# Performance work log

Measured on AMD Instinct MI355X. Metric: run time of the kernel, lower is better.

## Reference

```python
"""Two consecutive layers of a hybrid bidirectional encoder trunk.

Layer 0 (even): pre-RMSNorm -> ONE combined input projection whose columns are split into
  (A) multi-head latent attention: low-rank q latent and kv latent (each RMS-normed), per-head
      up-projections, decoupled rotary key shared by all heads, QK-norm, dense bidirectional
  (B) grouped-query attention with per-head QK-norm and 2-D axial rotary positions over the
      token grid (row = t // GRID_W, col = t % GRID_W), dense bidirectional
  both swept in 128-query blocks; head outputs concatenated -> ONE output projection -> residual.
Layer 1 (odd): pre-RMSNorm -> (C) windowed grouped-query attention (each token sees the
  tokens within +-128 of it) with a learned per-head sink logit, QK-norm and partial rotary
  (first quarter of each head's dims), computed in banded blocks -> output projection -> residual.
Every layer: pre-RMSNorm -> dense squared-ReLU MLP (hidden 4 * D_MODEL) -> residual.
Input x: (BATCH, SEQ, D_MODEL) float32. Output: (BATCH, SEQ, D_MODEL).
"""
import jax, jax.numpy as jnp
from jax import lax

D_MODEL = 2048
BATCH = 2
SEQ = 8192
DEPTH = 2

GRID_W = 64
Q_BLOCK = 128
NORM_EPS = 1e-6
ROPE_THETA = 500000.0
AXIAL_THETA = 10000.0
MLA_HEADS = 8
MLA_Q_LORA = 512
MLA_KV_LORA = 256
MLA_NOPE_DIM = 128
MLA_ROPE_DIM = 64
MLA_QK_DIM = MLA_NOPE_DIM + MLA_ROPE_DIM
MLA_V_DIM = 128
GQA_HEADS = 8
GQA_KV_HEADS = 2
GQA_HEAD_DIM = 128
SWA_HEADS = 32
SWA_KV_HEADS = 4
SWA_HEAD_DIM = 64
SWA_WINDOW = 128
SWA_ROT_DIM = SWA_HEAD_DIM // 4
D_FF = 4 * D_MODEL
EVEN_IN = MLA_Q_LORA + MLA_KV_LORA + MLA_ROPE_DIM + (GQA_HEADS + 2 * GQA_KV_HEADS) * GQA_HEAD_DIM
EVEN_OUT = MLA_HEADS * MLA_V_DIM + GQA_HEADS * GQA_HEAD_DIM
ODD_IN = (SWA_HEADS + 2 * SWA_KV_HEADS) * SWA_HEAD_DIM
ODD_OUT = SWA_HEADS * SWA_HEAD_DIM
N_EVEN = (DEPTH + 1) // 2
N_ODD = DEPTH // 2


def rms_norm(x, gain):
    xf = x.astype(jnp.float32)
    y = xf * lax.rsqrt(jnp.mean(xf * xf, axis=-1, keepdims=True) + NORM_EPS)
    return (y * gain.astype(jnp.float32)).astype(x.dtype)


def rope_table(pos, dim, theta):
    inv = jnp.float32(theta) ** (-jnp.arange(0, dim, 2, dtype=jnp.float32) / dim)
    ang = pos.astype(jnp.float32)[:, None] * inv[None, :]
    return jnp.cos(ang), jnp.sin(ang)


def apply_rope(x, cos, sin):
    half = x.shape[-1] // 2
    c = cos[None, :, None, :].astype(x.dtype)
    s = sin[None, :, None, :].astype(x.dtype)
    x1 = x[..., :half]
    x2 = x[..., half:]
    return jnp.concatenate([x1 * c - x2 * s, x2 * c + x1 * s], axis=-1)


def dense_block_attention(q, k, v, scale):
    B, S, Hq, dk = q.shape
    Hkv = k.shape[2]
    G = Hq // Hkv
    dv = v.shape[-1]
    nb = S // Q_BLOCK
    qb = jnp.swapaxes(q.reshape(B, nb, Q_BLOCK, Hkv, G, dk), 0, 1)

    def one_block(qblk):
        s = jnp.einsum('bqhgd,bkhd->bhgqk', qblk, k, preferred_element_type=jnp.float32) * scale
        p = jax.nn.softmax(s, axis=-1).astype(v.dtype)
        return jnp.einsum('bhgqk,bkhd->bqhgd', p, v)

    o = lax.map(one_block, qb)
    return jnp.swapaxes(o, 0, 1).reshape(B, S, Hq, dv)


def banded_window_attention(q, k, v, sink, scale):
    B, S, Hq, d = q.shape
    Hkv = k.shape[2]
    G = Hq // Hkv
    nb = S // Q_BLOCK
    span = Q_BLOCK + 2 * SWA_WINDOW
    pad = ((0, 0), (SWA_WINDOW, SWA_WINDOW), (0, 0), (0, 0))
    kp = jnp.pad(k, pad)
    vp = jnp.pad(v, pad)
    qb = jnp.swapaxes(q.reshape(B, nb, Q_BLOCK, Hkv, G, d), 0, 1)
    sink_b = sink.astype(jnp.float32).reshape(1, Hkv, G, 1, 1)
    offs_q = jnp.arange(Q_BLOCK)
    offs_k = jnp.arange(span) - SWA_WINDOW

    def one_block(args):
        i, qblk = args
        start = i * Q_BLOCK
        kblk = lax.dynamic_slice_in_dim(kp, start, span, axis=1)
        vblk = lax.dynamic_slice_in_dim(vp, start, span, axis=1)
        q_pos = start + offs_q
        k_pos = start + offs_k
        valid = (jnp.abs(q_pos[:, None] - k_pos[None, :]) <= SWA_WINDOW) & ((k_pos >= 0) & (k_pos < S))[None, :]
        s = jnp.einsum('bqhgd,bkhd->bhgqk', qblk, kblk, preferred_element_type=jnp.float32) * scale
        s = jnp.where(valid, s, -jnp.inf)
        m = jnp.maximum(jnp.max(s, axis=-1, keepdims=True), sink_b)
        p = jnp.exp(s - m)
        denom = jnp.sum(p, axis=-1, keepdims=True) + jnp.exp(sink_b - m)
        p = (p / denom).astype(v.dtype)
        return jnp.einsum('bhgqk,bkhd->bqhgd', p, vblk)

    o = lax.map(one_block, (jnp.arange(nb), qb))
    return jnp.swapaxes(o, 0, 1).reshape(B, S, Hq, d)


def even_mixer(h, w_in, q_lat_norm, kv_lat_norm, w_uq, w_ukv, q_norm, k_nope_norm, k_rope_norm,
               g_q_norm, g_k_norm, w_out, mla_cos, mla_sin, row_cos, row_sin, col_cos, col_sin):
    B, S, _ = h.shape
    proj = h @ w_in
    o1 = MLA_Q_LORA
    o2 = o1 + MLA_KV_LORA
    o3 = o2 + MLA_ROPE_DIM
    o4 = o3 + GQA_HEADS * GQA_HEAD_DIM
    o5 = o4 + GQA_KV_HEADS * GQA_HEAD_DIM
    c_q = proj[..., :o1]
    c_kv = proj[..., o1:o2]
    k_rope = proj[..., o2:o3]
    q_g = proj[..., o3:o4].reshape(B, S, GQA_HEADS, GQA_HEAD_DIM)
    k_g = proj[..., o4:o5].reshape(B, S, GQA_KV_HEADS, GQA_HEAD_DIM)
    v_g = proj[..., o5:].reshape(B, S, GQA_KV_HEADS, GQA_HEAD_DIM)

    q_a = (rms_norm(c_q, q_lat_norm) @ w_uq).reshape(B, S, MLA_HEADS, MLA_QK_DIM)
    q_a = rms_norm(q_a, q_norm)
    q_a = jnp.concatenate([q_a[..., :MLA_NOPE_DIM], apply_rope(q_a[..., MLA_NOPE_DIM:], mla_cos, mla_sin)], axis=-1)
    kv = (rms_norm(c_kv, kv_lat_norm) @ w_ukv).reshape(B, S, MLA_HEADS, MLA_NOPE_DIM + MLA_V_DIM)
    k_nope = rms_norm(kv[..., :MLA_NOPE_DIM], k_nope_norm)
    v_a = kv[..., MLA_NOPE_DIM:]
    k_r = apply_rope(rms_norm(k_rope, k_rope_norm)[:, :, None, :], mla_cos, mla_sin)
    k_a = jnp.concatenate([k_nope, jnp.broadcast_to(k_r, (B, S, MLA_HEADS, MLA_ROPE_DIM))], axis=-1)
    o_a = dense_block_attention(q_a, k_a, v_a, MLA_QK_DIM ** -0.5)

    half = GQA_HEAD_DIM // 2
    def axial(t):
        return jnp.concatenate([apply_rope(t[..., :half], row_cos, row_sin), apply_rope(t[..., half:], col_cos, col_sin)], axis=-1)
    q_g = axial(rms_norm(q_g, g_q_norm))
    k_g = axial(rms_norm(k_g, g_k_norm))
    o_g = dense_block_attention(q_g, k_g, v_g, GQA_HEAD_DIM ** -0.5)

    merged = jnp.concatenate([o_a.reshape(B, S, -1), o_g.reshape(B, S, -1)], axis=-1)
    return merged @ w_out


def odd_mixer(h, w_qkv, q_norm, k_norm, sink, w_out, swa_cos, swa_sin):
    B, S, _ = h.shape
    qkv = h @ w_qkv
    nq = SWA_HEADS * SWA_HEAD_DIM
    nk = SWA_KV_HEADS * SWA_HEAD_DIM
    q = rms_norm(qkv[..., :nq].reshape(B, S, SWA_HEADS, SWA_HEAD_DIM), q_norm)
    k = rms_norm(qkv[..., nq:nq + nk].reshape(B, S, SWA_KV_HEADS, SWA_HEAD_DIM), k_norm)
    v = qkv[..., nq + nk:].reshape(B, S, SWA_KV_HEADS, SWA_HEAD_DIM)
    q = jnp.concatenate([apply_rope(q[..., :SWA_ROT_DIM], swa_cos, swa_sin), q[..., SWA_ROT_DIM:]], axis=-1)
    k = jnp.concatenate([apply_rope(k[..., :SWA_ROT_DIM], swa_cos, swa_sin), k[..., SWA_ROT_DIM:]], axis=-1)
    o = banded_window_attention(q, k, v, sink, SWA_HEAD_DIM ** -0.5)
    return o.reshape(B, S, -1) @ w_out


def squared_relu_mlp(x, gain, w_up, w_down):
    h = rms_norm(x, gain) @ w_up
    return jnp.square(jax.nn.relu(h)) @ w_down


def _dense(k, shape):
    return jax.random.normal(k, shape, jnp.float32) * (shape[-2] ** -0.5)


def _gain(k, shape):
    return 1.0 + 0.02 * jax.random.normal(k, shape, jnp.float32)


def setup_inputs(seed: int = 0) -> dict:
    key = jax.random.key(seed)
    ks = jax.random.split(key, 22)
    return {
        'x': jax.random.normal(ks[0], (BATCH, SEQ, D_MODEL), jnp.float32),
        'even_norm': _gain(ks[1], (N_EVEN, D_MODEL)),
        'even_w_in': _dense(ks[2], (N_EVEN, D_MODEL, EVEN_IN)),
        'mla_q_lat_norm': _gain(ks[3], (N_EVEN, MLA_Q_LORA)),
        'mla_kv_lat_norm': _gain(ks[4], (N_EVEN, MLA_KV_LORA)),
        'mla_w_uq': _dense(ks[5], (N_EVEN, MLA_Q_LORA, MLA_HEADS * MLA_QK_DIM)),
        'mla_w_ukv': _dense(ks[6], (N_EVEN, MLA_KV_LORA, MLA_HEADS * (MLA_NOPE_DIM + MLA_V_DIM))),
        'mla_q_norm': _gain(ks[7], (N_EVEN, MLA_QK_DIM)),
        'mla_k_nope_norm': _gain(ks[8], (N_EVEN, MLA_NOPE_DIM)),
        'mla_k_rope_norm': _gain(ks[9], (N_EVEN, MLA_ROPE_DIM)),
        'gqa_q_norm': _gain(ks[10], (N_EVEN, GQA_HEAD_DIM)),
        'gqa_k_norm': _gain(ks[11], (N_EVEN, GQA_HEAD_DIM)),
        'even_w_out': _dense(ks[12], (N_EVEN, EVEN_OUT, D_MODEL)),
        'odd_norm': _gain(ks[13], (N_ODD, D_MODEL)),
        'odd_w_qkv': _dense(ks[14], (N_ODD, D_MODEL, ODD_IN)),
        'swa_q_norm': _gain(ks[15], (N_ODD, SWA_HEAD_DIM)),
        'swa_k_norm': _gain(ks[16], (N_ODD, SWA_HEAD_DIM)),
        'swa_sink': jax.random.normal(ks[17], (N_ODD, SWA_HEADS), jnp.float32),
        'odd_w_out': _dense(ks[18], (N_ODD, ODD_OUT, D_MODEL)),
        'mlp_norm': _gain(ks[19], (DEPTH, D_MODEL)),
        'mlp_w_up': _dense(ks[20], (DEPTH, D_MODEL, D_FF)),
        'mlp_w_down': _dense(ks[21], (DEPTH, D_FF, D_MODEL)),
    }


def reference(x, even_norm, even_w_in, mla_q_lat_norm, mla_kv_lat_norm, mla_w_uq, mla_w_ukv,
              mla_q_norm, mla_k_nope_norm, mla_k_rope_norm, gqa_q_norm, gqa_k_norm, even_w_out,
              odd_norm, odd_w_qkv, swa_q_norm, swa_k_norm, swa_sink, odd_w_out,
              mlp_norm, mlp_w_up, mlp_w_down):
    B, S, _ = x.shape
    rows = S // GRID_W
    pos = jnp.arange(S)
    row_pos = jnp.repeat(jnp.arange(rows), GRID_W)
    col_pos = jnp.tile(jnp.arange(GRID_W), rows)
    mla_cos, mla_sin = rope_table(pos, MLA_ROPE_DIM, ROPE_THETA)
    row_cos, row_sin = rope_table(row_pos, GQA_HEAD_DIM // 2, AXIAL_THETA)
    col_cos, col_sin = rope_table(col_pos, GQA_HEAD_DIM // 2, AXIAL_THETA)
    swa_cos, swa_sin = rope_table(pos, SWA_ROT_DIM, ROPE_THETA)
    for layer in range(DEPTH):
        i = layer // 2
        if layer % 2 == 0:
            x = x + even_mixer(rms_norm(x, even_norm[i]), even_w_in[i], mla_q_lat_norm[i], mla_kv_lat_norm[i],
                               mla_w_uq[i], mla_w_ukv[i], mla_q_norm[i], mla_k_nope_norm[i], mla_k_rope_norm[i],
                               gqa_q_norm[i], gqa_k_norm[i], even_w_out[i],
                               mla_cos, mla_sin, row_cos, row_sin, col_cos, col_sin)
        else:
            x = x + odd_mixer(rms_norm(x, odd_norm[i]), odd_w_qkv[i], swa_q_norm[i], swa_k_norm[i],
                              swa_sink[i], odd_w_out[i], swa_cos, swa_sin)
        x = x + squared_relu_mlp(x, mlp_norm[layer], mlp_w_up[layer], mlp_w_down[layer])
    return x
```

## Files before the change

kernel.hip:

```cpp
#include <hip/hip_runtime.h>
#include <hip/hip_cooperative_groups.h>
#include <cstdio>
#include <cstdint>
#include <cmath>
#include <cstring>
namespace cg = cooperative_groups;

namespace pg8 {
#define PG8_LAS __attribute__((address_space(3)))
typedef unsigned short bf16_t;
typedef short bf16x8 __attribute__((ext_vector_type(8)));
typedef float f32x4 __attribute__((ext_vector_type(4)));
typedef unsigned u32x4 __attribute__((ext_vector_type(4)));
constexpr int BM = 256, BK = 64, HALF = 128, HTB = HALF * BK * 2  , STAGE_BYTES = 8 * HTB, NXCD = 8, WGM = 8;

__host__ __device__ __forceinline__ int lds_byte(int r, int c) { const int st = (r >> 4) * 2 + (c >> 5), rr = r & 15, cc = c & 31, ob = rr * 64 + cc * 2; return st * 1024 + (ob ^ (((ob >> 9) & 1) << 5)); }
__host__ __device__ __forceinline__ void stage_rc(int b, int& R, int& C) { const int st = b / 1024, sb = b % 1024, swz = sb ^ (((sb >> 9) & 1) << 5); R = (st >> 1) * 16 + swz / 64; C = (st & 1) * 32 + (swz % 64) / 2; }
__host__ __device__ __forceinline__ int perm32(int rho) { const int n = rho >> 4, i = rho & 15; return 8 * (i >> 2) + 4 * n + (i & 3); }

struct Unit { int pm, pn; };
struct Gemm { const bf16_t* A; const bf16_t* Bt; int M, N, K; };

struct StaticOrder {
    int nM, nN, nwg, G, c;
// ... 278 lines not shown
template <int NCB> __device__ __forceinline__ void pv_all(f32x16* o, int vb, bf16x8 pa0, bf16x8 pa1, bf16x8 pa2, bf16x8 pa3) {
  pv_one<0, NCB>(o[0], vb, pa0, pa1, pa2, pa3); pv_one<1, NCB>(o[1], vb, pa0, pa1, pa2, pa3);
  if constexpr (NCB == 4) { pv_one<2, NCB>(o[2], vb, pa0, pa1, pa2, pa3); pv_one<3, NCB>(o[3], vb, pa0, pa1, pa2, pa3); }
}

template <int DK, int DV, bool SWA, bool TWO>
__device__ __forceinline__ void attn_unit(const bf16* __restrict__ Qrow, const bf16* __restrict__ Kh, const bf16* __restrict__ Vh, bf16* __restrict__ Ow, const int ldo,
                                          const int kstart, const int NT, const int qpos, const int seq, const int win,
                                          const float m_init, const float l_init, const float C, const float thr_raw, char* lds) {
  constexpr int NCB = DV / 32, SHM_V = KVBLK * DV * 2, SHM_K = KVBLK * DK * 2, KCH = DK / 8, VCH = DV / 8, NKC = DK / 64, NVC = DV / 64;
  int tid = threadIdx.x; asm volatile("" : "+v"(tid));
  const int wid = tid >> 6, lane = tid & 63, r32 = lane & 31, hi = lane >> 5;
  char* V_lds = lds; char* K_lds = lds + 2 * SHM_V;
  float* ws = (float*)(lds + 2 * SHM_V + 2 * SHM_K) + wid * 64; float* li_l = ws; float* al_l = ws + 32;
  float m_reg = m_init, l_reg = l_init; f32x16 o[NCB]; bf16x8 qr[DK / 16];
#pragma unroll
  for (int d = 0; d < NCB; ++d) o[d] = f32x16{};
#pragma unroll
  for (int d0 = 0; d0 < DK / 16; ++d0) qr[d0] = *reinterpret_cast<const bf16x8*>(Qrow + d0 * 16 + hi * 8);
  unsigned koff[NKC], voff[NVC]; int kdst[NKC], vdst[NVC], krow0 = 0;
#pragma unroll
  for (int i = 0; i < NKC; ++i) { const int c = tid + 512 * i, row = c / KCH, col = (c % KCH) * 8; koff[i] = (unsigned)(row * DK + col) * 2u; kdst[i] = kswz<DK>(row, col * 2); if (i == 0) krow0 = row; }
#pragma unroll
  for (int i = 0; i < NVC; ++i) { const int c = tid + 512 * i, row = c / VCH, col = (c % VCH) * 8; voff[i] = (unsigned)(row * DV + col) * 2u; vdst[i] = v_st<NCB>(row, col); }
  const int vb0 = (int)(uintptr_t)V_lds + v_rd_base(lane);
  int kb[4];
#pragma unroll
  for (int e = 0; e < 4; ++e) kb[e] = kswz<DK>(r32, (e * 16 + hi * 8) * 2);
  bf16x8 ks[NKC], vs[NVC];
#define SLOAD(k0) do { if constexpr (SWA) { static_assert(!SWA || (NKC == 1 && NVC == 1 && DK == DV), "SWA path: one chunk per thread"); \
      const int kr_ = min(max((k0) + krow0, 0), seq - 1) - krow0; const char* Kt = (const char*)Kh + (long)kr_ * (DK * 2); const char* Vt = (const char*)Vh + (long)kr_ * (DV * 2); \
      vs[0] = *reinterpret_cast<const bf16x8*>(Vt + voff[0]); ks[0] = *reinterpret_cast<const bf16x8*>(Kt + koff[0]); } \
    else { const char* Kt = (const char*)Kh + (long)(k0) * (DK * 2); const char* Vt = (const char*)Vh + (long)(k0) * (DV * 2); \
      _Pragma("unroll") for (int i = 0; i < NVC; ++i) vs[i] = *reinterpret_cast<const bf16x8*>(Vt + voff[i]); \
      _Pragma("unroll") for (int i = 0; i < NKC; ++i) ks[i] = *reinterpret_cast<const bf16x8*>(Kt + koff[i]); } } while (0)
#define SWRITE(b) do { _Pragma("unroll") for (int i = 0; i < NVC; ++i) *(bf16x8*)(V_lds + (b) * SHM_V + vdst[i]) = vs[i]; \
    _Pragma("unroll") for (int i = 0; i < NKC; ++i) *(bf16x8*)(K_lds + (b) * SHM_K + kdst[i]) = ks[i]; } while (0)
#define SWAIT() asm volatile("s_waitcnt vmcnt(0)" ::: "memory")
#define RESC(a) do { if (__any((a) < 1.f)) { if (hi == 0) al_l[r32] = (a); asm volatile("s_waitcnt lgkmcnt(0)" ::: "memory"); \
    _Pragma("unroll") for (int d = 0; d < NCB; ++d) _Pragma("unroll") for (int r = 0; r < 16; ++r) o[d][r] *= al_l[crow(r, hi)]; } } while (0)
#define MASK(P0, P1, k0) do { if constexpr (SWA) { const int kb = (k0) + 4 * hi; \
    _Pragma("unroll") for (int r = 0; r < 16; ++r) { const int kv = kb + (r & 3) + 8 * (r >> 2); const int dq = qpos - kv; \
      if (!(dq <= win && dq >= -win && kv >= 0 && kv < seq)) P0[r] = -INFINITY; \
      const int kv2 = kv + 32, dq2 = qpos - kv2; if (!(dq2 <= win && dq2 >= -win && kv2 >= 0 && kv2 < seq)) P1[r] = -INFINITY; } } } while (0)
  f32x16 pA0, pA1, pB0, pB1; float mnA, mnB, alA, alB; bf16x8 pa0, pa1, pa2, pa3;
  if constexpr (TWO) {
  SLOAD(kstart); SWAIT(); SWRITE(0); __syncthreads();
  qkt<DK>(pA0, pA1, K_lds, kb, qr); MASK(pA0, pA1, kstart); partialSM(pA0, pA1, m_reg, mnA, alA, C, thr_raw);
  SLOAD(kstart + KVBLK);
  SWAIT(); SWRITE(1); __syncthreads();
  for (int j = 1; j + 1 < NT; j += 2) {
    SBAR(); qkt<DK>(pB0, pB1, K_lds + SHM_K, kb, qr);
    finishSM(pA0, pA1, alA, l_reg, pa0, pa1, pa2, pa3); SBAR();
    SLOAD(kstart + (j + 1) * KVBLK); SBAR();
    pv_all<NCB>(o, vb0, pa0, pa1, pa2, pa3); MASK(pB0, pB1, kstart + j * KVBLK); partialSM(pB0, pB1, m_reg, mnB, alB, C, thr_raw);
    __syncthreads(); SWAIT(); SWRITE(0);
    RESC(alB); __syncthreads();
    SBAR(); qkt<DK>(pA0, pA1, K_lds, kb, qr);
    finishSM(pB0, pB1, alB, l_reg, pa0, pa1, pa2, pa3); SBAR();
    SLOAD(kstart + (j + 2) * KVBLK); SBAR();
    pv_all<NCB>(o, vb0 + SHM_V, pa0, pa1, pa2, pa3); MASK(pA0, pA1, kstart + (j + 1) * KVBLK); partialSM(pA0, pA1, m_reg, mnA, alA, C, thr_raw);
    __syncthreads(); SWAIT(); SWRITE(1);
    RESC(alA); __syncthreads();
  }
  SBAR(); qkt<DK>(pB0, pB1, K_lds + SHM_K, kb, qr);
  finishSM(pA0, pA1, alA, l_reg, pa0, pa1, pa2, pa3); SBAR();
  pv_all<NCB>(o, vb0, pa0, pa1, pa2, pa3); MASK(pB0, pB1, kstart + (NT - 1) * KVBLK); partialSM(pB0, pB1, m_reg, mnB, alB, C, thr_raw);
  RESC(alB);
  finishSM(pB0, pB1, alB, l_reg, pa0, pa1, pa2, pa3); SBAR();
  pv_all<NCB>(o, vb0 + SHM_V, pa0, pa1, pa2, pa3);
  } else {
    SLOAD(kstart); SWAIT(); SWRITE(0); __syncthreads();
    for (int j = 0; j < NT; ++j) {
      const int bsel = j & 1;
      if (j + 1 < NT) SLOAD(kstart + (j + 1) * KVBLK);
      SBAR(); qkt<DK>(pA0, pA1, K_lds + bsel * SHM_K, kb, qr); MASK(pA0, pA1, kstart + j * KVBLK); partialSM(pA0, pA1, m_reg, mnA, alA, C, thr_raw);
      RESC(alA);
      finishSM(pA0, pA1, alA, l_reg, pa0, pa1, pa2, pa3); SBAR();
      pv_all<NCB>(o, vb0 + bsel * SHM_V, pa0, pa1, pa2, pa3);
      if (j + 1 < NT) { SWAIT(); SWRITE(bsel ^ 1); }
      __syncthreads();
    }
  }
  if (hi == 0) li_l[r32] = l_reg; asm volatile("s_waitcnt lgkmcnt(0)" ::: "memory");
  float rli[16];
#pragma unroll
  for (int r = 0; r < 16; ++r) rli[r] = __builtin_amdgcn_rcpf(li_l[crow(r, hi)]);
  __syncthreads();
  { bf16* stg = (bf16*)lds + wid * (QBLK * DV);
#pragma unroll
    for (int r = 0; r < 16; ++r) { const int orow = crow(r, hi);
#pragma unroll
      for (int d0 = 0; d0 < NCB; ++d0) stg[orow * DV + d0 * 32 + r32] = (bf16)(cvtpk(o[d0][r] * rli[r], 0.f) & 0xffffu); }
    asm volatile("s_waitcnt lgkmcnt(0)" ::: "memory");
#pragma unroll
    for (int i = 0; i < (QBLK * VCH) / 64; ++i) { const int idx = i * 64 + lane, row = idx / VCH, ch = idx % VCH;
      const u32x4 v = *(const u32x4*)(stg + row * DV + ch * 8); *(u32x4*)(Ow + (long)row * ldo + ch * 8) = v; } }
  __syncthreads();
#undef SLOAD
#undef SWRITE
#undef SWAIT
#undef RESC
#undef MASK
}
#undef SBAR
}

#define LAS __attribute__((address_space(3)))
typedef unsigned short bf16;
typedef unsigned v4u __attribute__((ext_vector_type(4)));
typedef unsigned v2u __attribute__((ext_vector_type(2)));
typedef float f32x4 __attribute__((ext_vector_type(4)));
typedef float f32x2 __attribute__((ext_vector_type(2)));
constexpr int NWAVES = 8;
constexpr int BATCH = 2, SEQ = 8192, T = BATCH * SEQ, DM = 2048, DFF = 8192;
constexpr int EVEN_IN = 2368, EVEN_IN_P = 2560, ODD_IN = 2560;
constexpr float EPS = 1e-6f;
constexpr size_t MiB = 1u << 20;
constexpr size_t WS_WIN = 1 * MiB, WS_WUQ = 11 * MiB, WS_WUKV = 13 * MiB, WS_WOE = 14 * MiB, WS_WUP = 22 * MiB, WS_WDN = 54 * MiB;
constexpr size_t WS_WQKV = 1 * MiB, WS_WOO = 14 * MiB;
constexpr size_t WS_TMLA = 86 * MiB, WS_TAX = 88 * MiB, WS_TSWA = 92 * MiB;
constexpr size_t WS_XN = 93 * MiB;
constexpr size_t WS_MRG = WS_XN;
constexpr size_t AB = 157 * MiB;
constexpr size_t WS_U = AB;
constexpr size_t WS_PROJ = AB, WS_KVR = AB, WS_QAR = AB + 80 * MiB, WS_CQN = AB + 128 * MiB, WS_CKVN = AB + 144 * MiB, WS_KR = AB + 152 * MiB, WS_QG = AB + 154 * MiB,
                 WS_KG = AB + 186 * MiB, WS_VG = AB + 194 * MiB, WS_QA = AB + 202 * MiB, WS_KA = AB + 250 * MiB, WS_VA = AB + 298 * MiB;
constexpr size_t WS_SQ = AB + 80 * MiB, WS_SK = AB + 144 * MiB, WS_SV = AB + 152 * MiB;
constexpr size_t WS_END = AB + 330 * MiB;
static_assert(WS_END <= 512 * MiB && WS_U + 256 * MiB <= 512 * MiB, "workspace map");
#ifdef PROBE_NOLDS
constexpr int LDS_BYTES = 0;
#else
constexpr int LDS_BYTES = 131072 + 1024;
#endif

__device__ __forceinline__ unsigned cvtpk2(float lo, float hi) { unsigned r; asm volatile("v_cvt_pk_bf16_f32 %0, %1, %2" : "=v"(r) : "v"(lo), "v"(hi)); return r; }
__device__ __forceinline__ float bflo(unsigned w) { return __uint_as_float(w << 16); }
__device__ __forceinline__ float bfhi(unsigned w) { return __uint_as_float(w & 0xffff0000u); }
__device__ __forceinline__ void ld8(const bf16* p, float (&v)[8]) { const v4u w = *(const v4u*)p; v[0] = bflo(w.x); v[1] = bfhi(w.x); v[2] = bflo(w.y); v[3] = bfhi(w.y); v[4] = bflo(w.z); v[5] = bfhi(w.z); v[6] = bflo(w.w); v[7] = bfhi(w.w); }
__device__ __forceinline__ void st8(bf16* p, const float (&v)[8]) { v4u w; w.x = cvtpk2(v[0], v[1]); w.y = cvtpk2(v[2], v[3]); w.z = cvtpk2(v[4], v[5]); w.w = cvtpk2(v[6], v[7]); *(v4u*)p = w; }
__device__ __forceinline__ void ld4(const bf16* p, float (&v)[4]) { const v2u w = *(const v2u*)p; v[0] = bflo(w.x); v[1] = bfhi(w.x); v[2] = bflo(w.y); v[3] = bfhi(w.y); }
__device__ __forceinline__ void st4(bf16* p, const float (&v)[4]) { v2u w; w.x = cvtpk2(v[0], v[1]); w.y = cvtpk2(v[2], v[3]); *(v2u*)p = w; }
template <int W> __device__ __forceinline__ float grp_sum(float v) {
#pragma unroll
  for (int o = 1; o < W; o <<= 1) v += __shfl_xor(v, o);
  return v;
}
__device__ __forceinline__ float sumsq8(const float (&v)[8]) { float s = 0.f;
#pragma unroll
  for (int j = 0; j < 8; ++j) s += v[j] * v[j];
  return s; }

struct Args {
  const float* in[22]; float* out; unsigned char* ws;
  float inv_mla[32], inv_ax[32], inv_swa[8];
};

struct Ctx { int lane, wave, gw, NGW, G, vcu; unsigned char* ws; };

__device__ __forceinline__ void transpose_item(const float* W, int K, int N, bf16* WT, LAS float* scr, int item, int lane) {
  const int nblk = N / 32, kb = item / nblk, nb = item % nblk, k0 = 64 * kb, n0 = 32 * nb;
#pragma unroll 8
  for (int i = 0; i < 32; ++i) { const int kk = 2 * i + (lane >> 5); scr[kk * 33 + (lane & 31)] = W[(size_t)(k0 + kk) * N + n0 + (lane & 31)]; }
  asm volatile("s_waitcnt lgkmcnt(0)" ::: "memory");
  const int c = lane & 7;
#pragma unroll
  for (int j = 0; j < 4; ++j) { const int n = (lane >> 3) + 8 * j; const LAS float* s = scr + (8 * c) * 33 + n;
    v4u o; o.x = cvtpk2(s[0 * 33], s[1 * 33]); o.y = cvtpk2(s[2 * 33], s[3 * 33]); o.z = cvtpk2(s[4 * 33], s[5 * 33]); o.w = cvtpk2(s[6 * 33], s[7 * 33]);
    *(v4u*)(WT + (size_t)(n0 + n) * K + k0 + 8 * c) = o; }
  asm volatile("s_waitcnt lgkmcnt(0)" ::: "memory");
}
__device__ __forceinline__ void rms_row(const float* xrow, const float* gain, bf16* orow, int lane) {
  f32x4 v[8]; float s = 0.f;
#pragma unroll
  for (int j = 0; j < 8; ++j) { v[j] = *((const f32x4*)xrow + lane + 64 * j); s += (v[j].x * v[j].x + v[j].y * v[j].y) + (v[j].z * v[j].z + v[j].w * v[j].w); }
  const float rstd = 1.0f / sqrtf(grp_sum<64>(s) * (1.f / DM) + EPS);
#pragma unroll
  for (int j = 0; j < 8; ++j) { const f32x4 g = *((const f32x4*)gain + lane + 64 * j); v2u w; w.x = cvtpk2(v[j].x * rstd * g.x, v[j].y * rstd * g.y); w.y = cvtpk2(v[j].z * rstd * g.z, v[j].w * rstd * g.w);
    *((v2u*)orow + lane + 64 * j) = w; }
}
__device__ __forceinline__ void norm_phase(const Ctx& c, const float* x, const float* gain, bf16* xn) {
  for (int m = c.gw; m < T; m += c.NGW) rms_row(x + (size_t)m * DM, gain, xn + (size_t)m * DM, c.lane);
}
__device__ __forceinline__ f32x2 sincos_rev(float ang) {
  double fr = (double)ang * 0.15915494309189533577; fr -= rint(fr); const float f = (float)fr;
  return (f32x2){__builtin_amdgcn_cosf(f), __builtin_amdgcn_sinf(f)};
}

__device__ __forceinline__ void prologue(const Ctx& c, const Args& a, LAS unsigned char* lds) {
  LAS float* scr = (LAS float*)(lds + c.wave * 16384);
  unsigned char* ws = c.ws;
  int base = 0;
#define DO_W(inidx, K_, N_, off, srcoff) do { const int items = ((K_) / 64) * ((N_) / 32); const float* W = a.in[inidx] + (srcoff); bf16* WT = (bf16*)(ws + (off)); \
    const int first = (c.gw - (base % c.NGW) + c.NGW) % c.NGW; \
    for (int it = first; it < items; it += c.NGW) transpose_item(W, (K_), (N_), WT, scr, it, c.lane); \
    base += items; } while (0)
  DO_W(2, DM, EVEN_IN, WS_WIN, 0); DO_W(5, 512, 1536, WS_WUQ, 0); DO_W(6, 256, 2048, WS_WUKV, 0); DO_W(12, DM, DM, WS_WOE, 0);
  DO_W(20, DM, DFF, WS_WUP, 0); DO_W(21, DFF, DM, WS_WDN, 0);
#undef DO_W
  { v4u* z = (v4u*)((bf16*)(ws + WS_WIN) + (size_t)EVEN_IN * DM); const int n16 = (EVEN_IN_P - EVEN_IN) * DM / 8;
    for (int i = c.gw * 64 + c.lane; i < n16; i += c.NGW * 64) z[i] = (v4u){0u, 0u, 0u, 0u}; }
  { f32x2* tm = (f32x2*)(ws + WS_TMLA); f32x2* ta = (f32x2*)(ws + WS_TAX); f32x2* tsw = (f32x2*)(ws + WS_TSWA);
    const int gt = c.gw * 64 + c.lane, NT_ = c.NGW * 64;
    for (int i = gt; i < SEQ * 32; i += NT_) { const int s = i >> 5, f = i & 31; tm[i] = sincos_rev((float)s * a.inv_mla[f]); }
    for (int i = gt; i < SEQ * 64; i += NT_) { const int s = i >> 6, f = i & 63; const int pos = (f < 32) ? (s >> 6) : (s & 63); ta[i] = sincos_rev((float)pos * a.inv_ax[f & 31]); }
    for (int i = gt; i < SEQ * 8; i += NT_) { const int s = i >> 3, f = i & 7; tsw[i] = sincos_rev((float)s * a.inv_swa[f]); } }
  norm_phase(c, a.in[0], a.in[1], (bf16*)(ws + WS_XN));
}

__device__ __forceinline__ void convert_layer1(const Ctx& c, const Args& a, LAS unsigned char* lds) {
  LAS float* scr = (LAS float*)(lds + c.wave * 16384);
  unsigned char* ws = c.ws;
  int base = 0;
#define DO_W(inidx, K_, N_, off, srcoff) do { const int items = ((K_) / 64) * ((N_) / 32); const float* W = a.in[inidx] + (srcoff); bf16* WT = (bf16*)(ws + (off)); \
    const int first = (c.gw - (base % c.NGW) + c.NGW) % c.NGW; \
    for (int it = first; it < items; it += c.NGW) transpose_item(W, (K_), (N_), WT, scr, it, c.lane); \
    base += items; } while (0)
  DO_W(14, DM, ODD_IN, WS_WQKV, 0); DO_W(18, DM, DM, WS_WOO, 0); DO_W(20, DM, DFF, WS_WUP, (size_t)DM * DFF); DO_W(21, DFF, DM, WS_WDN, (size_t)DM * DFF);
#undef DO_W
}
__device__ __forceinline__ void post_proj(const Ctx& c, const Args& a) {
  unsigned char* ws = c.ws; const int l = c.lane;
  const bf16* PROJ = (const bf16*)(ws + WS_PROJ);
  bf16* CQN = (bf16*)(ws + WS_CQN); bf16* CKVN = (bf16*)(ws + WS_CKVN); bf16* KR = (bf16*)(ws + WS_KR);
  bf16* QG = (bf16*)(ws + WS_QG); bf16* KG = (bf16*)(ws + WS_KG); bf16* VG = (bf16*)(ws + WS_VG);
  const f32x2* tm = (const f32x2*)(ws + WS_TMLA); const f32x2* ta = (const f32x2*)(ws + WS_TAX);
  const float* g_qlat = a.in[3]; const float* g_kvlat = a.in[4]; const float* g_krope = a.in[9]; const float* g_gq = a.in[10]; const float* g_gk = a.in[11];
  for (int t = c.gw; t < T; t += c.NGW) {
    const int b = t / SEQ, s = t % SEQ; const bf16* pr = PROJ + (size_t)t * EVEN_IN_P;
    float v[8], o[8];
    { ld8(pr + 8 * l, v); const float rstd = 1.0f / sqrtf(grp_sum<64>(sumsq8(v)) * (1.f / 512) + EPS);
#pragma unroll
      for (int j = 0; j < 8; ++j) o[j] = v[j] * rstd * g_qlat[8 * l + j];
      st8(CQN + (size_t)t * 512 + 8 * l, o); }
    { const bool act = l < 40; if (act) ld8(pr + 512 + 8 * l, v); else {
#pragma unroll
        for (int j = 0; j < 8; ++j) v[j] = 0.f; }
      float ss = grp_sum<8>(sumsq8(v)); const float ss8 = ss; ss += __shfl_xor(ss, 8); ss += __shfl_xor(ss, 16);
      if (l < 32) { const float rstd = 1.0f / sqrtf(ss * (1.f / 256) + EPS);
#pragma unroll
        for (int j = 0; j < 8; ++j) o[j] = v[j] * rstd * g_kvlat[8 * l + j];
        st8(CKVN + (size_t)t * 256 + 8 * l, o); }
      const int lr = l & 7; const float rstd8 = 1.0f / sqrtf(ss8 * (1.f / 64) + EPS); float nv[8], pv_[8];
#pragma unroll
      for (int j = 0; j < 8; ++j) nv[j] = v[j] * rstd8 * g_krope[(8 * lr + j) & 63];
#pragma unroll
      for (int j = 0; j < 8; ++j) pv_[j] = __shfl_xor(nv[j], 4);
      if (l >= 32 && l < 40) {
#pragma unroll
        for (int j = 0; j < 8; ++j) { const f32x2 cs = tm[s * 32 + 8 * (lr & 3) + j]; o[j] = (lr & 4) ? (nv[j] * cs.x + pv_[j] * cs.y) : (nv[j] * cs.x - pv_[j] * cs.y); }
        st8(KR + (size_t)t * 64 + 8 * lr, o); } }
#pragma unroll
    for (int pass = 0; pass < 3; ++pass) {
      const int hl = l >> 4, ll = l & 15;
      ld8(pr + 832 + pass * 512 + 8 * l, v);
      const float rstd = 1.0f / sqrtf(grp_sum<16>(sumsq8(v)) * (1.f / 128) + EPS);
      const float* g = (pass < 2) ? g_gq : g_gk; float nv[8], pv_[8];
#pragma unroll
      for (int j = 0; j < 8; ++j) nv[j] = v[j] * rstd * g[8 * ll + j];
#pragma unroll
      for (int j = 0; j < 8; ++j) pv_[j] = __shfl_xor(nv[j], 4);
#pragma unroll
      for (int j = 0; j < 8; ++j) { const f32x2 cs = ta[s * 64 + ((ll & 8) ? 32 : 0) + 8 * (ll & 3) + j]; o[j] = (ll & 4) ? (nv[j] * cs.x + pv_[j] * cs.y) : (nv[j] * cs.x - pv_[j] * cs.y); }
      if (pass < 2) st8(QG + ((size_t)(b * 8 + pass * 4 + hl) * SEQ + s) * 128 + 8 * ll, o);
      else if (hl < 2) st8(KG + ((size_t)(b * 2 + hl) * SEQ + s) * 128 + 8 * ll, o);
      else st8(VG + ((size_t)(b * 2 + (hl - 2)) * SEQ + s) * 128 + 8 * ll, v);
    }
  }
}
__device__ __forceinline__ void post_mla(const Ctx& c, const Args& a) {
  unsigned char* ws = c.ws; const int l = c.lane, hl = l >> 4, ll = l & 15;
  const bf16* QAR = (const bf16*)(ws + WS_QAR); const bf16* KVR = (const bf16*)(ws + WS_KVR); const bf16* KR = (const bf16*)(ws + WS_KR);
  bf16* QA = (bf16*)(ws + WS_QA); bf16* KA = (bf16*)(ws + WS_KA); bf16* VA = (bf16*)(ws + WS_VA);
  const f32x2* tm = (const f32x2*)(ws + WS_TMLA);
  const float* g_q = a.in[7]; const float* g_kn = a.in[8];
  for (int t = c.gw; t < T; t += c.NGW) {
    const int b = t / SEQ, s = t % SEQ;
#pragma unroll
    for (int pass = 0; pass < 2; ++pass) {
      const int h = pass * 4 + hl;
      {
        const bf16* q = QAR + (size_t)t * 1536 + h * 192; float v[8], r[4], o[8], ro[4];
        ld8(q + 8 * ll, v); ld4(q + 128 + 4 * ll, r);
        float ss = sumsq8(v) + (r[0] * r[0] + r[1] * r[1]) + (r[2] * r[2] + r[3] * r[3]);
        const float rstd = 1.0f / sqrtf(grp_sum<16>(ss) * (1.f / 192) + EPS);
#pragma unroll
        for (int j = 0; j < 8; ++j) o[j] = v[j] * rstd * g_q[8 * ll + j];
        float nr[4], pr_[4];
#pragma unroll
        for (int j = 0; j < 4; ++j) nr[j] = r[j] * rstd * g_q[128 + 4 * ll + j];
#pragma unroll
        for (int j = 0; j < 4; ++j) pr_[j] = __shfl_xor(nr[j], 8);
#pragma unroll
        for (int j = 0; j < 4; ++j) { const f32x2 cs = tm[s * 32 + 4 * (ll & 7) + j]; ro[j] = (ll & 8) ? (nr[j] * cs.x + pr_[j] * cs.y) : (nr[j] * cs.x - pr_[j] * cs.y); }
        bf16* qo = QA + ((size_t)(b * 8 + h) * SEQ + s) * 192; st8(qo + 8 * ll, o); st4(qo + 128 + 4 * ll, ro); }
      {
        const bf16* kv = KVR + (size_t)t * 2048 + h * 256; float v[8], o[8];
        ld8(kv + 8 * ll, v);
        const float rstd = 1.0f / sqrtf(grp_sum<16>(sumsq8(v)) * (1.f / 128) + EPS);
#pragma unroll
        for (int j = 0; j < 8; ++j) o[j] = v[j] * rstd * g_kn[8 * ll + j];
        bf16* ko = KA + ((size_t)(b * 8 + h) * SEQ + s) * 192; st8(ko + 8 * ll, o);
        *(v2u*)(ko + 128 + 4 * ll) = *(const v2u*)(KR + (size_t)t * 64 + 4 * ll);
        *(v4u*)(VA + ((size_t)(b * 8 + h) * SEQ + s) * 128 + 8 * ll) = *(const v4u*)(kv + 128 + 8 * ll); }
    }
  }
}
__device__ __forceinline__ void post_qkv(const Ctx& c, const Args& a) {
  unsigned char* ws = c.ws; const int l = c.lane, hl = l >> 3, ll = l & 7;
  const bf16* QKV = (const bf16*)(ws + WS_PROJ);
  bf16* SQ = (bf16*)(ws + WS_SQ); bf16* SK = (bf16*)(ws + WS_SK); bf16* SV = (bf16*)(ws + WS_SV);
  const f32x2* tsw = (const f32x2*)(ws + WS_TSWA);
  const float* g_q = a.in[15]; const float* g_k = a.in[16];
  for (int t = c.gw; t < T; t += c.NGW) {
    const int b = t / SEQ, s = t % SEQ; const bf16* pr = QKV + (size_t)t * ODD_IN;
#pragma unroll
    for (int pass = 0; pass < 5; ++pass) {
      float v[8], o[8], nv[8], pv_[8];
      ld8(pr + pass * 512 + 8 * l, v);
      const float rstd = 1.0f / sqrtf(grp_sum<8>(sumsq8(v)) * (1.f / 64) + EPS);
      const float* g = (pass < 4) ? g_q : g_k;
#pragma unroll
      for (int j = 0; j < 8; ++j) nv[j] = v[j] * rstd * g[8 * ll + j];
#pragma unroll
      for (int j = 0; j < 8; ++j) pv_[j] = __shfl_xor(nv[j], 1);
#pragma unroll
      for (int j = 0; j < 8; ++j) { const f32x2 cs = tsw[s * 8 + j]; o[j] = (ll >= 2) ? nv[j] : ((ll & 1) ? (nv[j] * cs.x + pv_[j] * cs.y) : (nv[j] * cs.x - pv_[j] * cs.y)); }
      if (pass < 4) st8(SQ + ((size_t)(b * 32 + pass * 8 + hl) * SEQ + s) * 64 + 8 * ll, o);
      else if (hl < 4) st8(SK + ((size_t)(b * 4 + hl) * SEQ + s) * 64 + 8 * ll, o);
      else st8(SV + ((size_t)(b * 4 + (hl - 4)) * SEQ + s) * 64 + 8 * ll, v);
    }
  }
}

#ifdef NO_GEMM
#define GEMM_PHASE(EPI_T, epi, Aoff, Boff, N_, K_) do { (void)(epi); } while (0)
#else
#define GEMM_PHASE(EPI_T, epi, Aoff, Boff, N_, K_) do { \
    pg8::Gemm g_{(const pg8::bf16_t*)(ws + (Aoff)), (const pg8::bf16_t*)(ws + (Boff)), T, (N_), (K_)}; pg8::StaticOrder S_; S_.init(T, (N_), c.G, (int)blockIdx.x); \
    pg8::gemm_phase<EPI_T, pg8::StaticOrder, true, true>(ldsl, g_, S_, (epi)); } while (0)
#endif

__global__ void __launch_bounds__(NWAVES * 64, 2) fwd_megakernel(Args a) {
  extern __shared__ __attribute__((aligned(16))) unsigned char lds[];
#ifdef NO_SYNC
  struct { __device__ void sync() const { __syncthreads(); } } grid;
#else
  cg::grid_group grid = cg::this_grid();
#endif
  LAS unsigned char* ldsl = (LAS unsigned char*)lds;
#define MKCTX() do { int t_ = threadIdx.x; asm volatile("" : "+v"(t_)); c.lane = t_ & 63; c.wave = __builtin_amdgcn_readfirstlane(t_ >> 6); c.G = gridDim.x; \
    { const int bx = blockIdx.x; c.vcu = (c.G % 8 == 0) ? (bx % 8) * (c.G / 8) + bx / 8 : bx; } \
    c.gw = blockIdx.x * NWAVES + c.wave; c.NGW = c.G * NWAVES; c.ws = a.ws; } while (0)
  Ctx c; MKCTX();
  unsigned char* ws = a.ws;
  float* X = a.out;

#ifndef NO_PRO
  prologue(c, a, ldsl);
#endif
  grid.sync(); MKCTX();
  { pg8::EpiB<0> E{(pg8::bf16_t*)(ws + WS_PROJ), EVEN_IN_P}; GEMM_PHASE(pg8::EpiB<0>, E, WS_XN, WS_WIN, EVEN_IN_P, DM); }
  grid.sync(); MKCTX();
#ifndef NO_POST
  post_proj(c, a);
#endif
  grid.sync(); MKCTX();
  { pg8::EpiB<0> E{(pg8::bf16_t*)(ws + WS_QAR), 1536}; GEMM_PHASE(pg8::EpiB<0>, E, WS_CQN, WS_WUQ, 1536, 512); }
  { pg8::EpiB<0> E{(pg8::bf16_t*)(ws + WS_KVR), 2048}; GEMM_PHASE(pg8::EpiB<0>, E, WS_CKVN, WS_WUKV, 2048, 256); }
  grid.sync(); MKCTX();
#ifndef NO_POST
  post_mla(c, a);
#endif
  grid.sync(); MKCTX();
  {
    constexpr float L2E = 1.4426950408889634f;
    const int nper = (512 + c.G - 1) / c.G;
    for (int i = 0; i < nper; ++i) {
      const int u = c.vcu * nper + i; if (u >= 512) break;
      int tid = threadIdx.x; asm volatile("" : "+v"(tid)); const int wid = tid >> 6, lane = tid & 63, r32 = lane & 31;
      const int bh = u >> 5, qb = u & 31, b = bh >> 3, h = bh & 7;
      const float sc = 0.07216878364870322f;
      const att::bf16* Q = (const att::bf16*)(ws + WS_QA) + ((size_t)bh * SEQ + qb * 256 + wid * 32 + r32) * 192;
      const att::bf16* K = (const att::bf16*)(ws + WS_KA) + (size_t)bh * SEQ * 192;
      const att::bf16* V = (const att::bf16*)(ws + WS_VA) + (size_t)bh * SEQ * 128;
      att::bf16* O = (att::bf16*)(ws + WS_MRG) + ((size_t)b * SEQ + qb * 256 + wid * 32) * 2048 + h * 128;
#ifndef NO_A192
      att::attn_unit<192, 128, false, false>(Q, K, V, O, 2048, 0, SEQ / 64, 0, SEQ, 0, -1e30f, 0.f, sc * L2E, 8.f / sc, (char*)lds);
#endif
    }
    for (int i = 0; i < nper; ++i) {
      const int u = c.vcu * nper + i; if (u >= 512) break;
      int tid = threadIdx.x; asm volatile("" : "+v"(tid)); const int wid = tid >> 6, lane = tid & 63, r32 = lane & 31;
      const int bh = u >> 5, qb = u & 31, b = bh >> 3, h = bh & 7, kvh = h >> 2;
      const float sc = 0.08838834764831845f;
      const att::bf16* Q = (const att::bf16*)(ws + WS_QG) + ((size_t)bh * SEQ + qb * 256 + wid * 32 + r32) * 128;
      const att::bf16* K = (const att::bf16*)(ws + WS_KG) + (size_t)(b * 2 + kvh) * SEQ * 128;
      const att::bf16* V = (const att::bf16*)(ws + WS_VG) + (size_t)(b * 2 + kvh) * SEQ * 128;
      att::bf16* O = (att::bf16*)(ws + WS_MRG) + ((size_t)b * SEQ + qb * 256 + wid * 32) * 2048 + 1024 + h * 128;
#ifndef NO_A128
      att::attn_unit<128, 128, false, true>(Q, K, V, O, 2048, 0, SEQ / 64, 0, SEQ, 0, -1e30f, 0.f, sc * L2E, 8.f / sc, (char*)lds);
#endif
    }
  }
  grid.sync(); MKCTX();
  { pg8::EpiRes E{a.in[0], X, DM}; GEMM_PHASE(pg8::EpiRes, E, WS_MRG, WS_WOE, DM, DM); }
  grid.sync(); MKCTX();
#ifndef NO_POST
  norm_phase(c, X, a.in[19], (bf16*)(ws + WS_XN));
#endif
  grid.sync(); MKCTX();
  { pg8::EpiB<2> E{(pg8::bf16_t*)(ws + WS_U), DFF}; GEMM_PHASE(pg8::EpiB<2>, E, WS_XN, WS_WUP, DFF, DM); }
  grid.sync(); MKCTX();
  { pg8::EpiRes E{X, X, DM}; GEMM_PHASE(pg8::EpiRes, E, WS_U, WS_WDN, DM, DFF); }
  grid.sync(); MKCTX();
#ifndef NO_PRO
  convert_layer1(c, a, ldsl);
#endif
#ifndef NO_POST
  norm_phase(c, X, a.in[13], (bf16*)(ws + WS_XN));
#endif
  grid.sync(); MKCTX();
  { pg8::EpiB<0> E{(pg8::bf16_t*)(ws + WS_PROJ), ODD_IN}; GEMM_PHASE(pg8::EpiB<0>, E, WS_XN, WS_WQKV, ODD_IN, DM); }
  grid.sync(); MKCTX();
#ifndef NO_POST
  post_qkv(c, a);
#endif
  grid.sync(); MKCTX();
  {
    constexpr float L2E = 1.4426950408889634f; const float sc = 0.125f;
    const int nper = (2048 + c.G - 1) / c.G;
    for (int i = 0; i < nper; ++i) {
      const int u = c.vcu * nper + i; if (u >= 2048) break;
      int tid = threadIdx.x; asm volatile("" : "+v"(tid)); const int wid = tid >> 6, lane = tid & 63, r32 = lane & 31;
      const int b = u >> 10, kvh = (u >> 8) & 3, rb = u & 255, h = kvh * 8 + wid;
      const att::bf16* Q = (const att::bf16*)(ws + WS_SQ) + ((size_t)(b * 32 + h) * SEQ + rb * 32 + r32) * 64;
      const att::bf16* K = (const att::bf16*)(ws + WS_SK) + (size_t)(b * 4 + kvh) * SEQ * 64;
      const att::bf16* V = (const att::bf16*)(ws + WS_SV) + (size_t)(b * 4 + kvh) * SEQ * 64;
      att::bf16* O = (att::bf16*)(ws + WS_MRG) + ((size_t)b * SEQ + rb * 32) * 2048 + h * 64;
      const float sink = a.in[17][h];
#ifndef NO_A64
      att::attn_unit<64, 64, true, true>(Q, K, V, O, 2048, rb * 32 - 128, 6, rb * 32 + r32, SEQ, 128, sink / sc, 1.f, sc * L2E, 8.f / sc, (char*)lds);
#endif
    }
  }
  grid.sync(); MKCTX();
  { pg8::EpiRes E{X, X, DM}; GEMM_PHASE(pg8::EpiRes, E, WS_MRG, WS_WOO, DM, DM); }
  grid.sync(); MKCTX();
#ifndef NO_POST
  norm_phase(c, X, a.in[19] + DM, (bf16*)(ws + WS_XN));
#endif
  grid.sync(); MKCTX();
  { pg8::EpiB<2> E{(pg8::bf16_t*)(ws + WS_U), DFF}; GEMM_PHASE(pg8::EpiB<2>, E, WS_XN, WS_WUP, DFF, DM); }
  grid.sync(); MKCTX();
  { pg8::EpiRes E{X, X, DM}; GEMM_PHASE(pg8::EpiRes, E, WS_U, WS_WDN, DM, DFF); }
}

extern "C" void kernel_launch(void* const* d_in, const int* in_sizes, int n_in, void* d_out, int out_size, void* d_ws, size_t ws_size, hipStream_t stream) {
  static int grid = 0;
  if (grid == 0) {
    if (n_in != 22 || out_size != T * DM || ws_size < WS_END) { fprintf(stderr, "kernel_launch: unexpected shapes: n_in %d out %d ws %zu (need %zu)\n", n_in, out_size, ws_size, (size_t)WS_END); grid = -1; return; }
    int dev = 0, cus = 0, per_cu = 0;
    (void)hipGetDevice(&dev); (void)hipDeviceGetAttribute(&cus, hipDeviceAttributeMultiprocessorCount, dev);
    if (LDS_BYTES > 0 && hipFuncSetAttribute((const void*)fwd_megakernel, hipFuncAttributeMaxDynamicSharedMemorySize, LDS_BYTES) != hipSuccess) { fprintf(stderr, "kernel_launch: hipFuncSetAttribute failed\n"); grid = -1; return; }
    if (hipOccupancyMaxActiveBlocksPerMultiprocessor(&per_cu, (const void*)fwd_megakernel, NWAVES * 64, LDS_BYTES) != hipSuccess || per_cu < 1) { fprintf(stderr, "kernel_launch: occupancy query says %d\n", per_cu); per_cu = 1; }
    (void)hipGetLastError();
    grid = cus * 1;
    fprintf(stderr, "kernel_launch: grid %d (cus %d, per_cu %d)\n", grid, cus, per_cu);
  }
  if (grid < 0) return;
  Args a; memset(&a, 0, sizeof(a));
  for (int i = 0; i < 22; ++i) a.in[i] = (const float*)d_in[i];
  a.out = (float*)d_out; a.ws = (unsigned char*)d_ws;
  for (int f = 0; f < 32; ++f) { a.inv_mla[f] = (float)pow((double)500000.0f, -(double)(2 * f) / 64.0); a.inv_ax[f] = (float)pow((double)10000.0f, -(double)(2 * f) / 64.0); }
  for (int f = 0; f < 8; ++f) a.inv_swa[f] = (float)pow((double)500000.0f, -(double)(2 * f) / 16.0);
  void* args[] = {&a};
#ifdef PROBE_PLAIN
  hipLaunchKernelGGL(fwd_megakernel, dim3(grid), dim3(NWAVES * 64), LDS_BYTES, stream, a); hipError_t e = hipPeekAtLastError();
#else
  hipError_t e = hipLaunchCooperativeKernel((const void*)fwd_megakernel, dim3(grid), dim3(NWAVES * 64), args, LDS_BYTES, stream);
#endif
  if (e != hipSuccess) fprintf(stderr, "kernel_launch: cooperative launch failed: %s (grid %d)\n", hipGetErrorString(e), grid);
}
```

Baseline: 4.849 ms.

## Replace cooperative grid syncs with hierarchical per-XCD atomic barrier

Adds a two-level barrier: workgroups first meet on a per-XCD counter, then one leader per XCD meets on a global counter and releases its local group through a per-XCD generation word. All grid.sync seams after the first GEMM use it, aiming to cut the cross-die traffic and latency of the cooperative-groups grid barrier. The counters live in the first 16 KB of the workspace, which is zeroed with an extra memset before each launch. Per-block state is kept in LDS at a fixed offset, and spin loops have a timeout escape. This risks clashing with workspace data at offset zero, exceeding the LDS allocation, and silently breaking ordering if a timeout fires.

```diff
diff --git a/kernel.hip b/kernel.hip
--- a/kernel.hip
+++ b/kernel.hip
@@ -454,6 +454,74 @@
   for (int j = 0; j < 8; ++j) s += v[j] * v[j];
   return s; }
 
+#define XB_TMO      128
+#define XB_XCNT(j)  (256  + 64 * (j))
+#define XB_XSUB(j)  (1280 + 64 * (j))
+#define XB_XGEN(j)  (2304 + 64 * (j))
+#define XB_TOP      3328
+#define XB_TOPGEN   3392
+#define XCD_BAR_WORDS 3456
+#define XB_SPIN_CAP (1u << 18)
+
+__device__ __forceinline__ unsigned xb_ld(unsigned* p)              { return __hip_atomic_load(p, __ATOMIC_RELAXED, __HIP_MEMORY_SCOPE_AGENT); }
+__device__ __forceinline__ unsigned xb_add(unsigned* p, unsigned v) { return __hip_atomic_fetch_add(p, v, __ATOMIC_RELAXED, __HIP_MEMORY_SCOPE_AGENT); }
+__device__ __forceinline__ unsigned xb_xcc_id() { return (unsigned)__builtin_amdgcn_s_getreg((3 << 11) | 20) & 0xFu; }
+#define XB_SPIN(cond, bar) do { unsigned _sp = 0; while (cond) { __builtin_amdgcn_s_sleep(1); \
+    if ((++_sp & 255u) == 0u) { if (xb_ld(&(bar)[XB_TMO])) break; if (_sp > XB_SPIN_CAP) { atomicAdd(&(bar)[XB_TMO], 1u); break; } } } } while (0)
+
+struct XcdBarrier {
+    unsigned* bar; unsigned x;
+    volatile LAS unsigned* st;
+};
+
+__device__ __forceinline__ XcdBarrier xcd_barrier_post(unsigned* bar, volatile LAS unsigned* st) {
+    XcdBarrier b; b.bar = bar; b.x = xb_xcc_id(); b.st = st;
+    if (threadIdx.x == 0) (void)xb_add(&bar[XB_XCNT(b.x)], 1u);
+    return b;
+}
+__device__ __forceinline__ void xcd_barrier_complete(unsigned* bar, unsigned x, unsigned& nloc, unsigned& nx) {
+    const unsigned G = gridDim.x * gridDim.y * gridDim.z;
+    unsigned sum, cnt, mine, sp = 0u;
+    for (;;) {
+        sum = 0u; cnt = 0u; mine = 0u;
+#pragma unroll
+        for (unsigned j = 0; j < 16; ++j) { const unsigned c = xb_ld(&bar[XB_XCNT(j)]); sum += c; cnt += (c > 0u) ? 1u : 0u; mine = (j == x) ? c : mine; }
+        if (sum == G) break;
+        __builtin_amdgcn_s_sleep(1);
+        if ((++sp & 255u) == 0u) { if (xb_ld(&bar[XB_TMO])) break; if (sp > XB_SPIN_CAP) { atomicAdd(&bar[XB_TMO], 1u); break; } }
+    }
+    nloc = mine > 0u ? mine : 1u; nx = cnt > 0u ? cnt : 1u;
+}
+
+__device__ __forceinline__ void xcd_barrier(const XcdBarrier& b) {
+    asm volatile("s_waitcnt vmcnt(0)" ::: "memory");
+    __syncthreads();
+    if (threadIdx.x == 0) {
+        unsigned* bar = b.bar;
+        __builtin_amdgcn_s_waitcnt(0);
+        unsigned nloc = b.st[0], nx = b.st[1];
+        if (nloc == 0u) { xcd_barrier_complete(bar, b.x, nloc, nx); b.st[0] = nloc; b.st[1] = nx; }
+        const unsigned old = xb_add(&bar[XB_XSUB(b.x)], 1u);
+        const unsigned gen = old / nloc;
+        if (old + 1u == (gen + 1u) * nloc) {
+            __builtin_amdgcn_fence(__ATOMIC_RELEASE, "agent");
+            asm volatile("s_waitcnt vmcnt(0)" ::: "memory");
+            const unsigned og = xb_add(&bar[XB_TOP], 1u);
+            const unsigned tg = og / nx;
+            if (og + 1u == (tg + 1u) * nx) xb_add(&bar[XB_TOPGEN], 1u);
+            else XB_SPIN(xb_ld(&bar[XB_TOPGEN]) == tg, bar);
+            __builtin_amdgcn_fence(__ATOMIC_ACQUIRE, "agent");
+            xb_add(&bar[XB_XGEN(b.x)], 1u);
+            asm volatile("s_waitcnt vmcnt(0)" ::: "memory");
+        } else {
+            XB_SPIN(xb_ld(&bar[XB_XGEN(b.x)]) == gen, bar);
+            __builtin_amdgcn_fence(__ATOMIC_ACQUIRE, "agent");
+            asm volatile("s_waitcnt vmcnt(0)" ::: "memory");
+        }
+    }
+    __syncthreads();
+}
+
 struct Args {
   const float* in[22]; float* out; unsigned char* ws;
   float inv_mla[32], inv_ax[32], inv_swa[8];
@@ -656,6 +724,15 @@
     { const int bx = blockIdx.x; c.vcu = (c.G % 8 == 0) ? (bx % 8) * (c.G / 8) + bx / 8 : bx; } \
     c.gw = blockIdx.x * NWAVES + c.wave; c.NGW = c.G * NWAVES; c.ws = a.ws; } while (0)
   Ctx c; MKCTX();
+  volatile LAS unsigned* bst = (volatile LAS unsigned*)(ldsl + 131072 + 512);
+  if (threadIdx.x < 2) bst[threadIdx.x] = 0u;
+  __syncthreads();
+  XcdBarrier xbar = xcd_barrier_post((unsigned*)a.ws, bst);
+#ifdef USE_CG_ALL
+#define SEAM() do { grid.sync(); MKCTX(); } while (0)
+#else
+#define SEAM() do { xcd_barrier(xbar); MKCTX(); } while (0)
+#endif
   unsigned char* ws = a.ws;
   float* X = a.out;
 
@@ -664,18 +741,18 @@
 #endif
   grid.sync(); MKCTX();
   { pg8::EpiB<0> E{(pg8::bf16_t*)(ws + WS_PROJ), EVEN_IN_P}; GEMM_PHASE(pg8::EpiB<0>, E, WS_XN, WS_WIN, EVEN_IN_P, DM); }
-  grid.sync(); MKCTX();
+  SEAM();
 #ifndef NO_POST
   post_proj(c, a);
 #endif
-  grid.sync(); MKCTX();
+  SEAM();
   { pg8::EpiB<0> E{(pg8::bf16_t*)(ws + WS_QAR), 1536}; GEMM_PHASE(pg8::EpiB<0>, E, WS_CQN, WS_WUQ, 1536, 512); }
   { pg8::EpiB<0> E{(pg8::bf16_t*)(ws + WS_KVR), 2048}; GEMM_PHASE(pg8::EpiB<0>, E, WS_CKVN, WS_WUKV, 2048, 256); }
-  grid.sync(); MKCTX();
+  SEAM();
 #ifndef NO_POST
   post_mla(c, a);
 #endif
-  grid.sync(); MKCTX();
+  SEAM();
   {
     constexpr float L2E = 1.4426950408889634f;
     const int nper = (512 + c.G - 1) / c.G;
@@ -706,30 +783,30 @@
 #endif
     }
   }
-  grid.sync(); MKCTX();
+  SEAM();
   { pg8::EpiRes E{a.in[0], X, DM}; GEMM_PHASE(pg8::EpiRes, E, WS_MRG, WS_WOE, DM, DM); }
-  grid.sync(); MKCTX();
+  SEAM();
 #ifndef NO_POST
   norm_phase(c, X, a.in[19], (bf16*)(ws + WS_XN));
 #endif
-  grid.sync(); MKCTX();
+  SEAM();
   { pg8::EpiB<2> E{(pg8::bf16_t*)(ws + WS_U), DFF}; GEMM_PHASE(pg8::EpiB<2>, E, WS_XN, WS_WUP, DFF, DM); }
-  grid.sync(); MKCTX();
+  SEAM();
   { pg8::EpiRes E{X, X, DM}; GEMM_PHASE(pg8::EpiRes, E, WS_U, WS_WDN, DM, DFF); }
-  grid.sync(); MKCTX();
+  SEAM();
 #ifndef NO_PRO
   convert_layer1(c, a, ldsl);
 #endif
 #ifndef NO_POST
   norm_phase(c, X, a.in[13], (bf16*)(ws + WS_XN));
 #endif
-  grid.sync(); MKCTX();
+  SEAM();
   { pg8::EpiB<0> E{(pg8::bf16_t*)(ws + WS_PROJ), ODD_IN}; GEMM_PHASE(pg8::EpiB<0>, E, WS_XN, WS_WQKV, ODD_IN, DM); }
-  grid.sync(); MKCTX();
+  SEAM();
 #ifndef NO_POST
   post_qkv(c, a);
 #endif
-  grid.sync(); MKCTX();
+  SEAM();
   {
     constexpr float L2E = 1.4426950408889634f; const float sc = 0.125f;
     const int nper = (2048 + c.G - 1) / c.G;
@@ -747,15 +824,15 @@
 #endif
     }
   }
-  grid.sync(); MKCTX();
+  SEAM();
   { pg8::EpiRes E{X, X, DM}; GEMM_PHASE(pg8::EpiRes, E, WS_MRG, WS_WOO, DM, DM); }
-  grid.sync(); MKCTX();
+  SEAM();
 #ifndef NO_POST
   norm_phase(c, X, a.in[19] + DM, (bf16*)(ws + WS_XN));
 #endif
-  grid.sync(); MKCTX();
+  SEAM();
   { pg8::EpiB<2> E{(pg8::bf16_t*)(ws + WS_U), DFF}; GEMM_PHASE(pg8::EpiB<2>, E, WS_XN, WS_WUP, DFF, DM); }
-  grid.sync(); MKCTX();
+  SEAM();
   { pg8::EpiRes E{X, X, DM}; GEMM_PHASE(pg8::EpiRes, E, WS_U, WS_WDN, DM, DFF); }
 }
 
@@ -777,6 +854,7 @@
   a.out = (float*)d_out; a.ws = (unsigned char*)d_ws;
   for (int f = 0; f < 32; ++f) { a.inv_mla[f] = (float)pow((double)500000.0f, -(double)(2 * f) / 64.0); a.inv_ax[f] = (float)pow((double)10000.0f, -(double)(2 * f) / 64.0); }
   for (int f = 0; f < 8; ++f) a.inv_swa[f] = (float)pow((double)500000.0f, -(double)(2 * f) / 16.0);
+  if (hipMemsetAsync(d_ws, 0, 16384, stream) != hipSuccess) { fprintf(stderr, "kernel_launch: memset failed\n"); return; }
   void* args[] = {&a};
 #ifdef PROBE_PLAIN
   hipLaunchKernelGGL(fwd_megakernel, dim3(grid), dim3(NWAVES * 64), LDS_BYTES, stream, a); hipError_t e = hipPeekAtLastError();
```

Result: faster. 4.512 ms (-7.0%).
